# Performance work log

Measured on AMD Instinct MI355X. Metric: run time of the kernel, lower is better.

Reference implementation:

```python
"""Hybrid streaming-encoder trunk: DEPTH layers of a Griffin-style parallel-branch block.

Each layer:
  h   = RMSNorm(x)
  one combined input projection h @ w_in, columns partitioned into
      [gMLP u | gMLP v | diff-attn q | diff-attn k | diff-attn v | conv B | conv C | conv x | 3 gates]
  branch A: chunked gMLP spatial gating (128-position blocks, lower-triangular W_s per head group)
  branch B: differential attention (two softmax maps per head, learned lambda), QK-norm, ALiBi,
            block-causal 64-frame chunk mask, swept over 128-query blocks with growing key prefix
  branch C: short gated conv  B * causal_dwconv3(C * x)
  each branch projected to D_MODEL, merged by per-channel sigmoid gates, one output projection, residual
  then RMSNorm -> squared-ReLU MLP (4*D_MODEL) -> residual.
Input x: (BATCH, SEQ, D_MODEL) float32. Output: (BATCH, SEQ, D_MODEL).
Per-layer parameters are stacked on a leading DEPTH axis.
"""
import math
import jax, jax.numpy as jnp
from jax import lax
import numpy as np

D_MODEL = 1024
BATCH = 4
SEQ = 4096
DEPTH = 2

CHUNK = 64
Q_BLOCK = 128
A_WIDTH = D_MODEL // 2
A_GROUPS = 4
A_GROUP_DIM = A_WIDTH // A_GROUPS
A_BLOCK = 128
B_HEADS = 4
B_HEAD_DIM = 64
B_V_DIM = 2 * B_HEAD_DIM
B_QK = B_HEADS * 2 * B_HEAD_DIM
B_VW = B_HEADS * B_V_DIM
C_WIDTH = D_MODEL // 2
CONV_K = 3
N_BRANCH = 3
D_FF = 4 * D_MODEL
SPLIT_SIZES = [A_WIDTH, A_WIDTH, B_QK, B_QK, B_VW, C_WIDTH, C_WIDTH, C_WIDTH, N_BRANCH * D_MODEL]
N_IN = int(sum(SPLIT_SIZES))
SPLIT_IDX = [int(v) for v in np.cumsum(SPLIT_SIZES)[:-1]]
EPS = 1e-6


def rms_norm(x, w):
    xf = x.astype(jnp.float32)
    y = xf * lax.rsqrt(jnp.mean(xf * xf, axis=-1, keepdims=True) + EPS)
    return (y * w.astype(jnp.float32)).astype(x.dtype)


def alibi_slopes(n_heads):
    return 2.0 ** (-8.0 * jnp.arange(1, n_heads + 1, dtype=jnp.float32) / n_heads)


def gmlp_spatial_gating(a_u, a_v, vnorm_w, ws, bs):
    b, s, _ = a_u.shape
    u = jax.nn.gelu(a_u)
    v = rms_norm(jax.nn.gelu(a_v), vnorm_w)
    vb = v.reshape(b, s // A_BLOCK, A_BLOCK, A_GROUPS, A_GROUP_DIM)
    causal = jnp.tril(jnp.ones((A_BLOCK, A_BLOCK), dtype=ws.dtype))
    ws_c = ws * causal[None]
    sv = jnp.einsum('gts,bnsgc->bntgc', ws_c, vb) + bs.T[:, :, None]
    return u * sv.reshape(b, s, A_WIDTH)


def differential_attention(q, k, v, lam, slopes):
    s_len = q.shape[1]
    scale = B_HEAD_DIM ** -0.5
    outs = []
    for i in range(s_len // Q_BLOCK):
        kv_len = (i + 1) * Q_BLOCK
        q_blk = q[:, i * Q_BLOCK:kv_len]
        k_blk = k[:, :kv_len]
        v_blk = v[:, :kv_len]
        sc = jnp.einsum('bqhmd,bkhmd->bhmqk', q_blk, k_blk).astype(jnp.float32) * scale
        qpos = i * Q_BLOCK + jnp.arange(Q_BLOCK)
        kpos = jnp.arange(kv_len)
        dist = jnp.abs(qpos[:, None] - kpos[None, :]).astype(jnp.float32)
        bias = -slopes[:, None, None, None] * dist
        mask = (kpos[None, :] // CHUNK) <= (qpos[:, None] // CHUNK)
        p = jax.nn.softmax(jnp.where(mask, sc + bias, -jnp.inf), axis=-1)
        a = p[:, :, 0] - lam * p[:, :, 1]
        outs.append(jnp.einsum('bhqk,bkhe->bqhe', a.astype(v.dtype), v_blk))
    return jnp.concatenate(outs, axis=1)


def causal_depthwise_conv(z, w):
    kern = w.astype(z.dtype)[:, None, :]
    return lax.conv_general_dilated(z, kern, window_strides=(1,), padding=[(CONV_K - 1, 0)],
                                    dimension_numbers=('NWC', 'WIO', 'NWC'),
                                    feature_group_count=z.shape[-1])


def setup_inputs(seed: int = 0) -> dict:
    key = jax.random.key(seed)
    ks = jax.random.split(key, 24)
    L, D = DEPTH, D_MODEL
    nrm = lambda k, shape, sc: jax.random.normal(k, shape, jnp.float32) * sc
    tri = jnp.tril(jnp.ones((A_BLOCK, A_BLOCK), jnp.float32))
    return {
        "x": nrm(ks[0], (BATCH, SEQ, D), 1.0),
        "norm1_w": 1.0 + nrm(ks[1], (L, D), 0.02),
        "w_in": nrm(ks[2], (L, D, N_IN), D ** -0.5),
        "gate_b": nrm(ks[3], (L, N_BRANCH, D), 0.02),
        "a_vnorm_w": 1.0 + nrm(ks[4], (L, A_WIDTH), 0.02),
        "a_ws": nrm(ks[5], (L, A_GROUPS, A_BLOCK, A_BLOCK), 0.5 * A_BLOCK ** -0.5) * tri,
        "a_bs": 1.0 + nrm(ks[6], (L, A_GROUPS, A_BLOCK), 0.02),
        "b_qnorm_w": 1.0 + nrm(ks[7], (L, 2, B_HEAD_DIM), 0.02),
        "b_knorm_w": 1.0 + nrm(ks[8], (L, 2, B_HEAD_DIM), 0.02),
        "b_lam": nrm(ks[9], (L, 4, B_HEAD_DIM), 0.1),
        "b_subnorm_w": 1.0 + nrm(ks[10], (L, B_V_DIM), 0.02),
        "c_conv_w": nrm(ks[11], (L, CONV_K, C_WIDTH), CONV_K ** -0.5),
        "w_br_a": nrm(ks[12], (L, A_WIDTH, D), A_WIDTH ** -0.5),
        "w_br_b": nrm(ks[13], (L, B_VW, D), B_VW ** -0.5),
        "w_br_c": nrm(ks[14], (L, C_WIDTH, D), C_WIDTH ** -0.5),
        "w_out": nrm(ks[15], (L, D, D), D ** -0.5),
        "norm2_w": 1.0 + nrm(ks[16], (L, D), 0.02),
        "w_ff1": nrm(ks[17], (L, D, D_FF), D ** -0.5),
        "w_ff2": nrm(ks[18], (L, D_FF, D), D_FF ** -0.5),
    }


def reference(x, norm1_w, w_in, gate_b, a_vnorm_w, a_ws, a_bs, b_qnorm_w, b_knorm_w, b_lam,
              b_subnorm_w, c_conv_w, w_br_a, w_br_b, w_br_c, w_out, norm2_w, w_ff1, w_ff2):
    b, s, d = x.shape
    slopes = alibi_slopes(B_HEADS)
    for l in range(DEPTH):
        h = rms_norm(x, norm1_w[l])
        proj = h @ w_in[l]
        a_u, a_v, q, k, v, c_b, c_c, c_x, g_pre = jnp.split(proj, SPLIT_IDX, axis=-1)

        y_a = gmlp_spatial_gating(a_u, a_v, a_vnorm_w[l], a_ws[l], a_bs[l])

        q = rms_norm(q.reshape(b, s, B_HEADS, 2, B_HEAD_DIM), b_qnorm_w[l])
        k = rms_norm(k.reshape(b, s, B_HEADS, 2, B_HEAD_DIM), b_knorm_w[l])
        v = v.reshape(b, s, B_HEADS, B_V_DIM)
        lam_p = b_lam[l].astype(jnp.float32)
        lambda_init = 0.8 - 0.6 * math.exp(-0.3 * l)
        lam = (jnp.exp(jnp.sum(lam_p[0] * lam_p[1])) - jnp.exp(jnp.sum(lam_p[2] * lam_p[3]))
               + lambda_init)
        o = differential_attention(q, k, v, lam, slopes)
        o = rms_norm(o, b_subnorm_w[l]) * (1.0 - lambda_init)
        y_b = o.reshape(b, s, B_VW)

        y_c = c_b * causal_depthwise_conv(c_c * c_x, c_conv_w[l])

        gates = jax.nn.sigmoid((g_pre.reshape(b, s, N_BRANCH, d) + gate_b[l]).astype(jnp.float32)).astype(x.dtype)
        merged = (gates[:, :, 0] * (y_a @ w_br_a[l])
                  + gates[:, :, 1] * (y_b @ w_br_b[l])
                  + gates[:, :, 2] * (y_c @ w_br_c[l]))
        x = x + merged @ w_out[l]

        h2 = rms_norm(x, norm2_w[l])
        x = x + jnp.square(jax.nn.relu(h2 @ w_ff1[l])) @ w_ff2[l]
    return x
```

## Files before the change

kernel.hip:

```cpp
#include <hip/hip_runtime.h>
#include <hip/hip_cooperative_groups.h>
#include <cstdio>
#include <cstdint>
namespace cg = cooperative_groups;

#ifndef PROBE
#define PROBE 0
#endif
#ifndef MK_MULTI
#define MK_MULTI 0
#endif

namespace pg8 {
#define PG8_LAS __attribute__((address_space(3)))
typedef unsigned short bf16_t;
typedef short bf16x8 __attribute__((ext_vector_type(8)));
typedef float f32x4 __attribute__((ext_vector_type(4)));
typedef unsigned u32x4 __attribute__((ext_vector_type(4)));
typedef unsigned u32x2 __attribute__((ext_vector_type(2)));
constexpr int BM = 256, BK = 64, HALF = 128, HTB = HALF * BK * 2, STAGE_BYTES = 8 * HTB, NXCD = 8, WGM = 8;

__host__ __device__ __forceinline__ int lds_byte(int r, int c) { const int st = (r >> 4) * 2 + (c >> 5), rr = r & 15, cc = c & 31, ob = rr * 64 + cc * 2; return st * 1024 + (ob ^ (((ob >> 9) & 1) << 5)); }
__host__ __device__ __forceinline__ void stage_rc(int b, int& R, int& C) { const int st = b / 1024, sb = b % 1024, swz = sb ^ (((sb >> 9) & 1) << 5); R = (st >> 1) * 16 + swz / 64; C = (st & 1) * 32 + (swz % 64) / 2; }
__host__ __device__ __forceinline__ int perm32(int rho) { const int n = rho >> 4, i = rho & 15; return 8 * (i >> 2) + 4 * n + (i & 3); }
// ... 228 lines not shown
    bf16_t* PM; unsigned char* G8; const float* rowss; const float* gate_b; const float* qnw; const float* knw;
    __device__ __forceinline__ void operator()(f32x4 (&acc)[2][2][4][2], const pg8::Unit& u, int wr, int wc, int fr, int fq) const {
        const int row0 = u.pm * 256 + wr * 64 + fr;
        float rs[2][4];
#pragma unroll
        for (int ai = 0; ai < 2; ++ai)
#pragma unroll
            for (int m = 0; m < 4; ++m) rs[ai][m] = rsqrtf(rowss[row0 + ai * 128 + m * 16] * (1.f / DM) + EPS);
        const int pn = u.pn;
        if (pn < 4) {
            const int col0 = pn * 256 + wc * 32 + 8 * fq;
#pragma unroll
            for (int ai = 0; ai < 2; ++ai)
#pragma unroll
                for (int m = 0; m < 4; ++m) { bf16_t* rowp = PM + (size_t)(row0 + ai * 128 + m * 16) * NPM + col0; const float r = rs[ai][m];
#pragma unroll
                    for (int bj = 0; bj < 2; ++bj) { const f32x4 v0 = acc[ai][bj][m][0] * r, v1 = acc[ai][bj][m][1] * r; u32x4 w;
                        w.x = cvt_pk_bf16(gelu_tanh(v0[0]), gelu_tanh(v0[1])); w.y = cvt_pk_bf16(gelu_tanh(v0[2]), gelu_tanh(v0[3]));
                        w.z = cvt_pk_bf16(gelu_tanh(v1[0]), gelu_tanh(v1[1])); w.w = cvt_pk_bf16(gelu_tanh(v1[2]), gelu_tanh(v1[3]));
                        *(u32x4*)(rowp + bj * 128) = w; } }
        } else if (pn < 8) {
            const bool isq = pn < 6;
            const float* nw = (isq ? qnw : knw) + (wc & 1) * 64 + 8 * fq;
            const float extra = isq ? 0.125f * LOG2E : 1.f;
            float wv[2][8];
#pragma unroll
            for (int bj = 0; bj < 2; ++bj)
#pragma unroll
                for (int i = 0; i < 8; ++i) wv[bj][i] = nw[32 * bj + i] * extra;
            const int col0 = pn * 256 + 64 * wc + 8 * fq;
#pragma unroll
            for (int ai = 0; ai < 2; ++ai)
#pragma unroll
                for (int m = 0; m < 4; ++m) { bf16_t* rowp = PM + (size_t)(row0 + ai * 128 + m * 16) * NPM + col0; const float r = rs[ai][m];
                    f32x4 v[2][2]; float ss = 0.f;
#pragma unroll
                    for (int bj = 0; bj < 2; ++bj)
#pragma unroll
                        for (int n = 0; n < 2; ++n) { v[bj][n] = acc[ai][bj][m][n] * r; const f32x4 x = v[bj][n]; ss += (x[0] * x[0] + x[1] * x[1]) + (x[2] * x[2] + x[3] * x[3]); }
                    ss += __shfl_xor(ss, 16); ss += __shfl_xor(ss, 32);
                    const float rn = rsqrtf(ss * (1.f / 64.f) + EPS);
#pragma unroll
                    for (int bj = 0; bj < 2; ++bj) { const f32x4 v0 = v[bj][0] * rn, v1 = v[bj][1] * rn; u32x4 w;
                        w.x = cvt_pk_bf16(v0[0] * wv[bj][0], v0[1] * wv[bj][1]); w.y = cvt_pk_bf16(v0[2] * wv[bj][2], v0[3] * wv[bj][3]);
                        w.z = cvt_pk_bf16(v1[0] * wv[bj][4], v1[1] * wv[bj][5]); w.w = cvt_pk_bf16(v1[2] * wv[bj][6], v1[3] * wv[bj][7]);
                        *(u32x4*)(rowp + bj * 32) = w; } }
        } else if (pn < 16) {
            const int col0 = pn * 256 + wc * 32 + 8 * fq;
#pragma unroll
            for (int ai = 0; ai < 2; ++ai)
#pragma unroll
                for (int m = 0; m < 4; ++m) { bf16_t* rowp = PM + (size_t)(row0 + ai * 128 + m * 16) * NPM + col0; const float r = rs[ai][m];
#pragma unroll
                    for (int bj = 0; bj < 2; ++bj) { const f32x4 v0 = acc[ai][bj][m][0] * r, v1 = acc[ai][bj][m][1] * r; u32x4 w;
                        w.x = cvt_pk_bf16(v0[0], v0[1]); w.y = cvt_pk_bf16(v0[2], v0[3]); w.z = cvt_pk_bf16(v1[0], v1[1]); w.w = cvt_pk_bf16(v1[2], v1[3]);
                        *(u32x4*)(rowp + bj * 128) = w; } }
        } else {
            const int col0 = (pn - 16) * 256 + wc * 32 + 8 * fq;
            f32x4 bv[2][2];
#pragma unroll
            for (int bj = 0; bj < 2; ++bj)
#pragma unroll
                for (int n = 0; n < 2; ++n) bv[bj][n] = *(const f32x4*)(gate_b + col0 + bj * 128 + 4 * n);
#pragma unroll
            for (int ai = 0; ai < 2; ++ai)
#pragma unroll
                for (int m = 0; m < 4; ++m) { unsigned char* rowp = G8 + (size_t)(row0 + ai * 128 + m * 16) * NG + col0; const float r = rs[ai][m];
#pragma unroll
                    for (int bj = 0; bj < 2; ++bj) { unsigned q[8];
#pragma unroll
                        for (int n = 0; n < 2; ++n)
#pragma unroll
                            for (int e = 0; e < 4; ++e) { const float gx = sigmoidf(acc[ai][bj][m][n][e] * r + bv[bj][n][e]); q[4 * n + e] = (unsigned)__builtin_fminf(gx * 256.f, 255.f); }
                        u32x2 w; w.x = q[0] | (q[1] << 8) | (q[2] << 16) | (q[3] << 24); w.y = q[4] | (q[5] << 8) | (q[6] << 16) | (q[7] << 24);
                        *(u32x2*)(rowp + bj * 128) = w; } }
        }
    }
};

struct EpiBranch {
    static constexpr bool PERM = true, ACCUM = true;
    bf16_t* O; const unsigned char* G8;
    __device__ __forceinline__ void operator()(f32x4 (&acc)[2][2][4][2], const pg8::Unit& u, int wr, int wc, int fr, int fq) const {
        const int row0 = u.pm * 256 + wr * 64 + fr, col0 = u.pn * 256 + wc * 32 + 8 * fq, j = u.j;
#pragma unroll
        for (int ai = 0; ai < 2; ++ai)
#pragma unroll
            for (int m = 0; m < 4; ++m) { const size_t row = (size_t)(row0 + ai * 128 + m * 16);
#pragma unroll
                for (int bj = 0; bj < 2; ++bj) {
                    const u32x2 ga = *(const u32x2*)(G8 + row * NG + j * 1024 + col0 + bj * 128);
                    float f[8];
#pragma unroll
                    for (int e = 0; e < 4; ++e) { f[e] = g8f((ga.x >> (8 * e)) & 0xffu); f[4 + e] = g8f((ga.y >> (8 * e)) & 0xffu); }
                    if (j < 2) {
                        const u32x2 gb = *(const u32x2*)(G8 + row * NG + (j + 1) * 1024 + col0 + bj * 128);
#pragma unroll
                        for (int e = 0; e < 4; ++e) { f[e] *= __builtin_amdgcn_rcpf(g8f((gb.x >> (8 * e)) & 0xffu)); f[4 + e] *= __builtin_amdgcn_rcpf(g8f((gb.y >> (8 * e)) & 0xffu)); }
                    }
#pragma unroll
                    for (int e = 0; e < 4; ++e) { acc[ai][bj][m][0][e] *= f[e]; acc[ai][bj][m][1][e] *= f[4 + e]; }
                    if (j == 2) { const f32x4 v0 = acc[ai][bj][m][0], v1 = acc[ai][bj][m][1]; u32x4 w;
                        w.x = cvt_pk_bf16(v0[0], v0[1]); w.y = cvt_pk_bf16(v0[2], v0[3]); w.z = cvt_pk_bf16(v1[0], v1[1]); w.w = cvt_pk_bf16(v1[2], v1[3]);
                        *(u32x4*)(O + row * DM + col0 + bj * 128) = w; }
                } }
    }
};

struct EpiResid {
    static constexpr bool PERM = false, ACCUM = false;
    const float* xin; float* xout; bf16_t* xb; float* rowss;
    __device__ __forceinline__ void operator()(f32x4 (&acc)[2][2][4][2], const pg8::Unit& u, int wr, int wc, int fr, int fq) const {
        const int row0 = u.pm * 256 + wr * 64 + fr, col0 = u.pn * 256 + wc * 32 + 4 * fq;
#pragma unroll
        for (int ai = 0; ai < 2; ++ai)
#pragma unroll
            for (int m = 0; m < 4; ++m) { const int row = row0 + ai * 128 + m * 16; const size_t off = (size_t)row * DM + col0; float ss = 0.f;
#pragma unroll
                for (int bj = 0; bj < 2; ++bj)
#pragma unroll
                    for (int n = 0; n < 2; ++n) { const size_t o = off + bj * 128 + n * 16; const f32x4 x = *(const f32x4*)(xin + o) + acc[ai][bj][m][n];
                        *(f32x4*)(xout + o) = x;
                        if (xb) { u32x2 w; w.x = cvt_pk_bf16(x[0], x[1]); w.y = cvt_pk_bf16(x[2], x[3]); *(u32x2*)(xb + o) = w; ss += (x[0] * x[0] + x[1] * x[1]) + (x[2] * x[2] + x[3] * x[3]); } }
                if (xb) { ss += __shfl_xor(ss, 16); ss += __shfl_xor(ss, 32); if (fq == 0) atomicAdd(rowss + row, ss); } }
    }
};

struct EpiFF1 {
    static constexpr bool PERM = true, ACCUM = false;
    bf16_t* O; const float* rowss;
    __device__ __forceinline__ void operator()(f32x4 (&acc)[2][2][4][2], const pg8::Unit& u, int wr, int wc, int fr, int fq) const {
        const int row0 = u.pm * 256 + wr * 64 + fr, col0 = u.pn * 256 + wc * 32 + 8 * fq;
#pragma unroll
        for (int ai = 0; ai < 2; ++ai)
#pragma unroll
            for (int m = 0; m < 4; ++m) { const int row = row0 + ai * 128 + m * 16; const float r = rsqrtf(rowss[row] * (1.f / DM) + EPS); bf16_t* rowp = O + (size_t)row * FF + col0;
#pragma unroll
                for (int bj = 0; bj < 2; ++bj) { f32x4 v0 = acc[ai][bj][m][0] * r, v1 = acc[ai][bj][m][1] * r;
#pragma unroll
                    for (int e = 0; e < 4; ++e) { const float a = __builtin_fmaxf(v0[e], 0.f), b = __builtin_fmaxf(v1[e], 0.f); v0[e] = a * a; v1[e] = b * b; }
                    u32x4 w; w.x = cvt_pk_bf16(v0[0], v0[1]); w.y = cvt_pk_bf16(v0[2], v0[3]); w.z = cvt_pk_bf16(v1[0], v1[1]); w.w = cvt_pk_bf16(v1[2], v1[3]);
                    *(u32x4*)(rowp + bj * 128) = w; } }
    }
};

template <bool INPERM>
__device__ __forceinline__ void transpose_item(const float* W, const float* kscale, int K, int N, bf16_t* WT, LAS float* scr, int item, int lane) {
    const int nblk = N / 32, kb = item / nblk, nb = item % nblk, k0 = 64 * kb, n0 = 32 * nb;
#pragma unroll 8
    for (int i = 0; i < 32; ++i) { const int kk = 2 * i + (lane >> 5); float v = W[(size_t)(k0 + kk) * N + n0 + (lane & 31)]; if (kscale) v *= kscale[k0 + kk]; scr[kk * 33 + (lane & 31)] = v; }
    asm volatile("s_waitcnt lgkmcnt(0)" ::: "memory");
    const int c = lane & 7;
    const int r0 = INPERM ? inproj_phys(n0) : n0;
#pragma unroll
    for (int j = 0; j < 4; ++j) { const int n = (lane >> 3) + 8 * j; const LAS float* s = scr + (8 * c) * 33 + n;
        u32x4 o; o.x = cvt_pk_bf16(s[0 * 33], s[1 * 33]); o.y = cvt_pk_bf16(s[2 * 33], s[3 * 33]); o.z = cvt_pk_bf16(s[4 * 33], s[5 * 33]); o.w = cvt_pk_bf16(s[6 * 33], s[7 * 33]);
        *(u32x4*)(WT + (size_t)(r0 + n) * K + k0 + 8 * c) = o; }
    asm volatile("s_waitcnt lgkmcnt(0)" ::: "memory");
}
constexpr int IT_WIN = 16 * 224, IT_BR = 8 * 32, IT_OUT = 16 * 32, IT_F1 = 16 * 128, IT_F2 = 64 * 32;
__device__ __forceinline__ void convert_region_a(const Args& a, int l, LAS unsigned char* lds, int gw, int ngw, int wave, int lane) {
    LAS float* scr = (LAS float*)(lds + wave * 16384);
    unsigned char* ws = a.ws;
    constexpr int NIT = IT_WIN + 3 * IT_BR + IT_OUT;
    for (int it = gw; it < NIT; it += ngw) {
        int r = it;
        if (r < IT_WIN) { transpose_item<true>(a.in[2] + (size_t)l * DM * NIN, a.in[1] + l * DM, DM, NIN, (bf16_t*)(ws + WS_WIN), scr, r, lane); continue; } r -= IT_WIN;
        if (r < 3 * IT_BR) { const int j = r / IT_BR; transpose_item<false>(a.in[12 + j] + (size_t)l * 512 * DM, nullptr, 512, DM, (bf16_t*)(ws + WS_WBR + j * MiB), scr, r % IT_BR, lane); continue; } r -= 3 * IT_BR;
        transpose_item<false>(a.in[15] + (size_t)l * DM * DM, nullptr, DM, DM, (bf16_t*)(ws + WS_WOUT), scr, r, lane);
    }
}
__device__ __forceinline__ void convert_region_b(const Args& a, int l, LAS unsigned char* lds, int gw, int ngw, int wave, int lane) {
    LAS float* scr = (LAS float*)(lds + wave * 16384);
    unsigned char* ws = a.ws;
    constexpr int NIT = IT_F1 + IT_F2;
    for (int it = gw; it < NIT; it += ngw) {
        int r = it;
        if (r < IT_F1) { transpose_item<false>(a.in[17] + (size_t)l * DM * FF, a.in[16] + l * DM, DM, FF, (bf16_t*)(ws + WS_WF1), scr, r, lane); continue; } r -= IT_F1;
        transpose_item<false>(a.in[18] + (size_t)l * FF * DM, nullptr, FF, DM, (bf16_t*)(ws + WS_WF2), scr, r, lane);
    }
}

namespace att {
typedef short bf16x8 __attribute__((ext_vector_type(8)));
typedef short s16x4 __attribute__((ext_vector_type(4)));
typedef short v4i16_t __attribute__((ext_vector_type(4)));
typedef float f32x16 __attribute__((ext_vector_type(16)));
typedef float f32x2_t __attribute__((ext_vector_type(2))); typedef __bf16 bf16x2_t __attribute__((ext_vector_type(2)));
__device__ __forceinline__ unsigned cvtpk_s(float lo, float hi) { f32x2_t v = {lo, hi}; bf16x2_t b = __builtin_convertvector(v, bf16x2_t); return __builtin_bit_cast(unsigned, b); }
__device__ __forceinline__ s16x4 vtr(const LAS unsigned char* p) { return __builtin_bit_cast(s16x4, __builtin_amdgcn_ds_read_tr16_b64_v4i16((LAS v4i16_t*)p)); }
constexpr int KSTR = 144, VSTR = 320, KMAP = 64 * KSTR, V_OFF = 2 * KMAP, BUF = V_OFF + 64 * VSTR;
__device__ __forceinline__ bf16x8 pack8(const f32x16& p, int o) {
    u32x4 w; w.x = cvtpk_s(p[o], p[o + 1]); w.y = cvtpk_s(p[o + 2], p[o + 3]); w.z = cvtpk_s(p[o + 4], p[o + 5]); w.w = cvtpk_s(p[o + 6], p[o + 7]); return __builtin_bit_cast(bf16x8, w); }

__device__ __forceinline__ void attn_unit(bf16_t* PM, bf16_t* obase, int opitch, int b, int h, int qb, float lam, float post, const float* subw, LAS unsigned char* lds, int tid) {
    const int lane = tid & 63, wid = __builtin_amdgcn_readfirstlane(tid >> 6), r32 = lane & 31, hi = lane >> 5, m = wid >> 2, qs = wid & 3;
    const int qpos = 128 * qb + 32 * qs + r32;
    bf16_t* base = PM + (size_t)b * SEQ * NPM;
    bf16_t* qrow = base + (size_t)qpos * NPM + C_Q + h * 128;
    bf16_t* orow = obase + (size_t)(b * SEQ + qpos) * opitch + h * 128;
    bf16x8 qr[4];
#pragma unroll
    for (int d0 = 0; d0 < 4; ++d0) qr[d0] = *(const bf16x8*)(qrow + m * 64 + d0 * 16 + hi * 8);
    const int NT = 2 * (qb + 1), my_nt = (qs < 2) ? NT - 1 : NT;
    const float sl2 = __builtin_amdgcn_exp2f(-2.f * (float)(h + 1)) * LOG2E;
    const bf16_t* gk = base + (size_t)(tid >> 3) * NPM + C_K + h * 128 + (tid & 7) * 8;
    const bf16_t* gv = base + (size_t)(tid >> 4) * NPM + C_V + h * 128 + (tid & 15) * 8;
    const int lk = (tid >> 3) * KSTR + (tid & 7) * 16, lv = V_OFF + (tid >> 4) * VSTR + (tid & 15) * 16;
    u32x4 st0, st1, st2, st3;
#define ATT_LOAD(t) do { const size_t ro = (size_t)(t) * 64 * NPM; st0 = *(const u32x4*)(gk + ro); st1 = *(const u32x4*)(gk + ro + 64); st2 = *(const u32x4*)(gv + ro); st3 = *(const u32x4*)(gv + ro + (size_t)32 * NPM); } while (0)
#define ATT_STORE(bufp) do { *(LAS u32x4*)((bufp) + lk) = st0; *(LAS u32x4*)((bufp) + KMAP + lk) = st1; *(LAS u32x4*)((bufp) + lv) = st2; *(LAS u32x4*)((bufp) + lv + 32 * VSTR) = st3; } while (0)
    __syncthreads();
    ATT_LOAD(0); ATT_STORE(lds);
    __syncthreads();
    f32x16 OT[4];
#pragma unroll
    for (int eb = 0; eb < 4; ++eb)
#pragma unroll
        for (int r = 0; r < 16; ++r) OT[eb][r] = 0.f;
    float mrun = -1e30f, lsum = 0.f;
    for (int t = 0; t < NT; ++t) {
        LAS unsigned char* buf = lds + (t & 1) * BUF;
        if (t + 1 < NT) ATT_LOAD(t + 1);
        if (t < my_nt) {
            const LAS unsigned char* kp = buf + m * KMAP + r32 * KSTR + hi * 16;
            f32x16 p0, p1;
#pragma unroll
            for (int r = 0; r < 16; ++r) { p0[r] = 0.f; p1[r] = 0.f; }
#pragma unroll
            for (int d0 = 0; d0 < 4; ++d0) {
                const bf16x8 ka = *(const LAS bf16x8*)(kp + d0 * 32), kb2 = *(const LAS bf16x8*)(kp + 32 * KSTR + d0 * 32);
                p0 = __builtin_amdgcn_mfma_f32_32x32x16_bf16(ka, qr[d0], p0, 0, 0, 0);
                p1 = __builtin_amdgcn_mfma_f32_32x32x16_bf16(kb2, qr[d0], p1, 0, 0, 0);
            }
            const float dq = (float)(qpos - 64 * t - 4 * hi);
            float mt = -1e30f;
#pragma unroll
            for (int r = 0; r < 16; ++r) { const float c = (float)((r & 3) + 8 * (r >> 2));
                p0[r] = __builtin_fmaf(-sl2, __builtin_fabsf(dq - c), p0[r]); p1[r] = __builtin_fmaf(-sl2, __builtin_fabsf(dq - (c + 32.f)), p1[r]);
                mt = __builtin_fmaxf(mt, __builtin_fmaxf(p0[r], p1[r])); }
            mt = __builtin_fmaxf(mt, __shfl_xor(mt, 32));
            const float mnew = __builtin_fmaxf(mrun, mt);
            if (__any(mnew > mrun)) {
                const float alpha = __builtin_amdgcn_exp2f(mrun - mnew); lsum *= alpha;
#pragma unroll
                for (int eb = 0; eb < 4; ++eb)
#pragma unroll
                    for (int r = 0; r < 16; ++r) OT[eb][r] *= alpha;
                mrun = mnew;
            }
            float sacc = 0.f;
#pragma unroll
            for (int r = 0; r < 16; ++r) { p0[r] = __builtin_amdgcn_exp2f(p0[r] - mrun); p1[r] = __builtin_amdgcn_exp2f(p1[r] - mrun); sacc += p0[r] + p1[r]; }
            lsum += sacc;
            bf16x8 pf[4]; pf[0] = pack8(p0, 0); pf[1] = pack8(p0, 8); pf[2] = pack8(p1, 0); pf[3] = pack8(p1, 8);
            const LAS unsigned char* vp = buf + V_OFF + (4 * hi + ((lane & 15) >> 2)) * VSTR + ((lane >> 4) & 1) * 32 + (lane & 3) * 8;
#pragma unroll
            for (int s4 = 0; s4 < 4; ++s4)
#pragma unroll
                for (int eb = 0; eb < 4; ++eb) {
                    const s16x4 vlo = vtr(vp + (16 * s4) * VSTR + eb * 64), vhi = vtr(vp + (16 * s4 + 8) * VSTR + eb * 64);
                    const bf16x8 vf = (bf16x8){vlo[0], vlo[1], vlo[2], vlo[3], vhi[0], vhi[1], vhi[2], vhi[3]};
                    OT[eb] = __builtin_amdgcn_mfma_f32_32x32x16_bf16(vf, pf[s4], OT[eb], 0, 0, 0);
                }
        }
        if (t + 1 < NT) ATT_STORE(lds + ((t + 1) & 1) * BUF);
        __syncthreads();
    }
#undef ATT_LOAD
#undef ATT_STORE
    lsum += __shfl_xor(lsum, 32);
    const float inv = 1.f / lsum;
#pragma unroll
    for (int eb = 0; eb < 4; ++eb)
#pragma unroll
        for (int r = 0; r < 16; ++r) OT[eb][r] *= inv;
    LAS float* X = (LAS float*)(lds + qs * 16384) + lane;
    if (m == 1) {
#pragma unroll
        for (int eb = 0; eb < 4; ++eb)
#pragma unroll
            for (int r = 0; r < 16; ++r) X[(eb * 16 + r) * 64] = OT[eb][r];
    }
    __syncthreads();
    if (m == 0) {
        float ss = 0.f;
#pragma unroll
        for (int eb = 0; eb < 4; ++eb)
#pragma unroll
            for (int r = 0; r < 16; ++r) { const float o = OT[eb][r] - lam * X[(eb * 16 + r) * 64]; OT[eb][r] = o; ss += o * o; }
        ss += __shfl_xor(ss, 32);
        const float rn = rsqrtf(ss * (1.f / 128.f) + EPS) * post;
#pragma unroll
        for (int eb = 0; eb < 4; ++eb)
#pragma unroll
            for (int rg = 0; rg < 4; ++rg) { const int e = 32 * eb + 8 * rg + 4 * hi; const f32x4 w4 = *(const f32x4*)(subw + e);
                u32x2 w; w.x = cvtpk_s(OT[eb][4 * rg] * rn * w4[0], OT[eb][4 * rg + 1] * rn * w4[1]); w.y = cvtpk_s(OT[eb][4 * rg + 2] * rn * w4[2], OT[eb][4 * rg + 3] * rn * w4[3]);
                *(u32x2*)(orow + e) = w; }
    }
}
}

__device__ __forceinline__ void gmlp_unit(bf16_t* PM, bf16_t* obase, int opitch, const float* vnw, const float* ws_g, const float* bs_g, int rowbase, int g, LAS unsigned char* lds, int tid) {
    LAS float* Vt = (LAS float*)lds; LAS float* Wsl = (LAS float*)(lds + 65536);
    __syncthreads();
    {
        const int row = tid >> 2, part = tid & 3;
        const bf16_t* rp = PM + (size_t)(rowbase + row) * NPM + C_AV;
        float ss = 0.f;
#pragma unroll
        for (int i = 0; i < 16; ++i) { const u32x4 w = *(const u32x4*)(rp + part * 128 + i * 8);
            const float a0 = bf_lo(w.x), a1 = bf_hi(w.x), a2 = bf_lo(w.y), a3 = bf_hi(w.y), a4 = bf_lo(w.z), a5 = bf_hi(w.z), a6 = bf_lo(w.w), a7 = bf_hi(w.w);
            ss += (a0 * a0 + a1 * a1) + (a2 * a2 + a3 * a3) + (a4 * a4 + a5 * a5) + (a6 * a6 + a7 * a7); }
        ss += __shfl_xor(ss, 1); ss += __shfl_xor(ss, 2);
        const float r = rsqrtf(ss * (1.f / 512.f) + EPS);
        const int c0 = part * 32;
#pragma unroll
        for (int i = 0; i < 4; ++i) { const u32x4 w = *(const u32x4*)(rp + g * 128 + c0 + i * 8); const float* nw = vnw + g * 128 + c0 + i * 8;
            f32x4 lo, hi; lo[0] = bf_lo(w.x) * r * nw[0]; lo[1] = bf_hi(w.x) * r * nw[1]; lo[2] = bf_lo(w.y) * r * nw[2]; lo[3] = bf_hi(w.y) * r * nw[3];
            hi[0] = bf_lo(w.z) * r * nw[4]; hi[1] = bf_hi(w.z) * r * nw[5]; hi[2] = bf_lo(w.w) * r * nw[6]; hi[3] = bf_hi(w.w) * r * nw[7];
            *(LAS f32x4*)(Vt + row * 128 + c0 + i * 8) = lo; *(LAS f32x4*)(Vt + row * 128 + c0 + i * 8 + 4) = hi; }
#pragma unroll 4
        for (int i = 0; i < 8; ++i) { const int e4 = (i * 512 + tid) * 4, t = e4 >> 7, s = e4 & 127; f32x4 w = *(const f32x4*)(ws_g + e4);
#pragma unroll
            for (int e = 0; e < 4; ++e) if (s + e > t) w[e] = 0.f;
            *(LAS f32x4*)(Wsl + e4) = w; }
    }
    __syncthreads();
    const int c = tid & 127, tg = tid >> 7;
    float acc[32];
#pragma unroll
    for (int i = 0; i < 32; ++i) acc[i] = 0.f;
    const int smax = 32 * (tg + 1);
    for (int s = 0; s < smax; s += 4) {
        const float v0 = Vt[s * 128 + c], v1 = Vt[(s + 1) * 128 + c], v2 = Vt[(s + 2) * 128 + c], v3 = Vt[(s + 3) * 128 + c];
#pragma unroll
        for (int i = 0; i < 32; ++i) { const f32x4 w = *(const LAS f32x4*)(Wsl + (32 * tg + i) * 128 + s); acc[i] += (w[0] * v0 + w[1] * v1) + (w[2] * v2 + w[3] * v3); }
    }
#pragma unroll
    for (int i = 0; i < 32; ++i) { const int t = 32 * tg + i; bf16_t* p = PM + (size_t)(rowbase + t) * NPM + C_AU + g * 128 + c;
        const float uu = __uint_as_float((unsigned)(*p) << 16); const float y = uu * (acc[i] + bs_g[t]);
        obase[(size_t)(rowbase + t) * opitch + g * 128 + c] = (bf16_t)(cvt_pk_bf16(y, 0.f) & 0xffffu); }
}

__device__ __forceinline__ void conv_items(bf16_t* PM, const float* cw, int gtid, int gthreads) {
    for (int idx = gtid; idx < M * 64; idx += gthreads) {
        const int row = idx >> 6, c0 = (idx & 63) * 8, spos = row & (SEQ - 1);
        bf16_t* rp = PM + (size_t)row * NPM;
        float z[3][8];
#pragma unroll
        for (int j = 0; j < 3; ++j) { const int dt = 2 - j;
            if (spos >= dt) { const u32x4 a = *(const u32x4*)(rp - (size_t)dt * NPM + C_CC + c0), b = *(const u32x4*)(rp - (size_t)dt * NPM + C_CX + c0);
                z[j][0] = bf_lo(a.x) * bf_lo(b.x); z[j][1] = bf_hi(a.x) * bf_hi(b.x); z[j][2] = bf_lo(a.y) * bf_lo(b.y); z[j][3] = bf_hi(a.y) * bf_hi(b.y);
                z[j][4] = bf_lo(a.z) * bf_lo(b.z); z[j][5] = bf_hi(a.z) * bf_hi(b.z); z[j][6] = bf_lo(a.w) * bf_lo(b.w); z[j][7] = bf_hi(a.w) * bf_hi(b.w);
            } else {
#pragma unroll
                for (int e = 0; e < 8; ++e) z[j][e] = 0.f; } }
        const u32x4 cb = *(const u32x4*)(rp + C_CB + c0);
        float y[8];
#pragma unroll
        for (int e = 0; e < 8; ++e) y[e] = cw[c0 + e] * z[0][e] + cw[512 + c0 + e] * z[1][e] + cw[1024 + c0 + e] * z[2][e];
        u32x4 w; w.x = cvt_pk_bf16(bf_lo(cb.x) * y[0], bf_hi(cb.x) * y[1]); w.y = cvt_pk_bf16(bf_lo(cb.y) * y[2], bf_hi(cb.y) * y[3]);
        w.z = cvt_pk_bf16(bf_lo(cb.z) * y[4], bf_hi(cb.z) * y[5]); w.w = cvt_pk_bf16(bf_lo(cb.w) * y[6], bf_hi(cb.w) * y[7]);
        *(u32x4*)(rp + C_CB + c0) = w;
    }
}

constexpr int N_PHASES = 1 + 6 * DEPTH;
__global__ void __launch_bounds__(NWAVES * 64, 2) fwd_kernel(Args args) {
    extern __shared__ __attribute__((aligned(16))) unsigned char lds_raw[];
    LAS unsigned char* lds = (LAS unsigned char*)lds_raw;
    const int G = gridDim.x, bx = blockIdx.x, ngw = G * NWAVES, gthreads = G * NWAVES * 64;
#define TIDS() int tid_ = threadIdx.x; asm volatile("" : "+v"(tid_)); const int tid = tid_, lane = tid & 63, wave = __builtin_amdgcn_readfirstlane(tid >> 6), gw = bx * NWAVES + wave, gtid = bx * (NWAVES * 64) + tid; (void)lane; (void)gw; (void)gtid
    unsigned char* ws = args.ws;
    float* ROWSS = (float*)(ws + WS_CTL);
    bf16_t* XB = (bf16_t*)(ws + WS_XB); bf16_t* PM = (bf16_t*)(ws + WS_PM); bf16_t* XBM = (bf16_t*)(ws + WS_PM); bf16_t* HB = (bf16_t*)(ws + WS_HB);
    unsigned char* G8 = ws + WS_G8;
    const int lo = args.ph_lo, hi = args.ph_hi;
#if !MK_MULTI
    cg::grid_group grid = cg::this_grid();
    volatile LAS unsigned* bst = (volatile LAS unsigned*)(lds + RING_BYTES + 512);
    if (threadIdx.x < 2) bst[threadIdx.x] = 0u;
    __syncthreads();
    const XcdBarrier xbar = xcd_barrier_post((unsigned*)(ws + WS_BAR), bst);
#define SEAM(ph) do { if ((ph) + 1 < hi) { if ((ph) == 0) grid.sync(); else xcd_barrier(xbar); if (PROBE == 6) { xcd_barrier(xbar); xcd_barrier(xbar); } } } while (0)
#else
#define SEAM(ph) do { } while (0)
#endif
#define IN(k) (lo <= (k) && (k) < hi)

    if (IN(0)) {
        TIDS();
        for (int rep = 0; rep < (PROBE == 1 ? 2 : 1); ++rep) {
        convert_region_a(args, 0, lds, gw, ngw, wave, lane);
        convert_region_b(args, 0, lds, gw, ngw, wave, lane); }
        const float* x = args.in[0];
        for (int r = gw; r < M; r += ngw) {
            const f32x4* xr = (const f32x4*)(x + (size_t)r * DM) + lane; u32x2* o = (u32x2*)(XB + (size_t)r * DM) + lane; float s = 0.f;
#pragma unroll
            for (int j = 0; j < 4; ++j) { const f32x4 v = xr[64 * j]; s += (v[0] * v[0] + v[1] * v[1]) + (v[2] * v[2] + v[3] * v[3]); u32x2 w; w.x = cvt_pk_bf16(v[0], v[1]); w.y = cvt_pk_bf16(v[2], v[3]); o[64 * j] = w; }
            s = wave_sum(s); if (lane == 0) ROWSS[r] = s;
        }
        SEAM(0);
    }
    for (int l = 0; l < DEPTH; ++l) {
        const int pb = 1 + 6 * l;
        const float* xres_in = (l == 0) ? args.in[0] : args.out;
        if (IN(pb + 0)) {
            pg8::Gemm g{XB, (const bf16_t*)(ws + WS_WIN), DM, DM, 0, 0, 0}; pg8::StaticOrder S; S.init(M, NIN, G, bx);
            EpiInProj E{PM, G8, ROWSS + (size_t)(2 * l) * M, args.in[3] + l * NG, args.in[7] + l * 128, args.in[8] + l * 128};
            pg8::gemm_phase<EpiInProj, pg8::StaticOrder>(lds, g, S, E);
#if PROBE == 2
            pg8::gemm_phase<EpiInProj, pg8::StaticOrder>(lds, g, S, E);
#endif
            SEAM(pb + 0);
        }
        if (IN(pb + 1)) {
            TIDS();
            if (l == 1) convert_region_b(args, 1, lds, gw, ngw, wave, lane);
            const float* lp = args.in[9] + l * 256;
            const float sa = wave_sum(lp[lane] * lp[64 + lane]), sb = wave_sum(lp[128 + lane] * lp[192 + lane]);
            const float lam_init = 0.8f - 0.6f * expf(-0.3f * (float)l);
            const float lam = expf(sa) - expf(sb) + lam_init;
#if PROBE == 4
            for (int pi = bx; pi < 256; pi += G) { const int bh = pi >> 4, sq = pi & 15;
                att::attn_unit(PM, XB, DM, bh >> 2, bh & 3, 31 - sq, lam, 1.f - lam_init, args.in[10] + l * 128, lds, tid);
                att::attn_unit(PM, XB, DM, bh >> 2, bh & 3, sq, lam, 1.f - lam_init, args.in[10] + l * 128, lds, tid); }
#endif
            for (int pi = bx; pi < 256; pi += G) { const int bh = pi >> 4, sq = pi & 15;
                att::attn_unit(PM, PM + C_Q, NPM, bh >> 2, bh & 3, 31 - sq, lam, 1.f - lam_init, args.in[10] + l * 128, lds, tid);
                att::attn_unit(PM, PM + C_Q, NPM, bh >> 2, bh & 3, sq, lam, 1.f - lam_init, args.in[10] + l * 128, lds, tid); }
#if PROBE == 5
            for (int uu = bx; uu < 512; uu += G) { const int g4 = uu & 3, blk = uu >> 2;
                gmlp_unit(PM, XB, DM, args.in[4] + l * 512, args.in[5] + (size_t)(l * 4 + g4) * 16384, args.in[6] + (l * 4 + g4) * 128, blk * 128, g4, lds, tid); }
#endif
            for (int uu = bx; uu < 512; uu += G) { const int g4 = uu & 3, blk = uu >> 2;
                gmlp_unit(PM, PM + C_AU, NPM, args.in[4] + l * 512, args.in[5] + (size_t)(l * 4 + g4) * 16384, args.in[6] + (l * 4 + g4) * 128, blk * 128, g4, lds, tid); }
            conv_items(PM, args.in[11] + l * 1536, gtid, gthreads);
            SEAM(pb + 1);
        }
        if (IN(pb + 2)) {
            pg8::Gemm g{PM + C_AU, (const bf16_t*)(ws + WS_WBR), NPM, 512, (size_t)(C_Q - C_AU) * 2, (size_t)(C_CB - C_AU) * 2, MiB}; pg8::StaticOrder S; S.init(M, DM, G, bx, 3);
            EpiBranch E{XB, G8};
            pg8::gemm_phase<EpiBranch, pg8::StaticOrder>(lds, g, S, E);
#if PROBE == 7
            pg8::gemm_phase<EpiBranch, pg8::StaticOrder>(lds, g, S, E);
#endif
            SEAM(pb + 2);
        }
        if (IN(pb + 3)) {
            pg8::Gemm g{XB, (const bf16_t*)(ws + WS_WOUT), DM, DM, 0, 0, 0}; pg8::StaticOrder S; S.init(M, DM, G, bx);
            EpiResid E{xres_in, args.out, XBM, ROWSS + (size_t)(2 * l + 1) * M};
            pg8::gemm_phase<EpiResid, pg8::StaticOrder>(lds, g, S, E);
            SEAM(pb + 3);
        }
        if (IN(pb + 4)) {
            if (l == 0) { TIDS(); convert_region_a(args, 1, lds, gw, ngw, wave, lane); }
            __syncthreads();
            pg8::Gemm g{XBM, (const bf16_t*)(ws + WS_WF1), DM, DM, 0, 0, 0}; pg8::StaticOrder S; S.init(M, FF, G, bx);
            EpiFF1 E{HB, ROWSS + (size_t)(2 * l + 1) * M};
            pg8::gemm_phase<EpiFF1, pg8::StaticOrder>(lds, g, S, E);
#if PROBE == 3
            pg8::gemm_phase<EpiFF1, pg8::StaticOrder>(lds, g, S, E);
#endif
            SEAM(pb + 4);
        }
        if (IN(pb + 5)) {
            pg8::Gemm g{HB, (const bf16_t*)(ws + WS_WF2), FF, FF, 0, 0, 0}; pg8::StaticOrder S; S.init(M, DM, G, bx);
            EpiResid E{args.out, args.out, (l + 1 < DEPTH) ? XB : nullptr, ROWSS + (size_t)(2 * l + 2 < 4 ? 2 * l + 2 : 0) * M};
            pg8::gemm_phase<EpiResid, pg8::StaticOrder>(lds, g, S, E);
            SEAM(pb + 5);
        }
    }
#undef IN
#undef SEAM
}

extern "C" void kernel_launch(void* const* d_in, const int* in_sizes, int n_in, void* d_out, int out_size, void* d_ws, size_t ws_size, hipStream_t stream) {
    static int grid = 0;
    if (grid == 0) {
        if (n_in != 19 || in_sizes[0] != M * DM || out_size != M * DM || ws_size < WS_END) { fprintf(stderr, "kernel_launch: unexpected shapes / workspace (%d inputs, ws %zu)\n", n_in, ws_size); grid = -1; return; }
        int dev = 0, cus = 0, per_cu = 0;
        if (hipGetDevice(&dev) != hipSuccess || hipDeviceGetAttribute(&cus, hipDeviceAttributeMultiprocessorCount, dev) != hipSuccess) { grid = -1; return; }
        if (hipFuncSetAttribute((const void*)fwd_kernel, hipFuncAttributeMaxDynamicSharedMemorySize, LDS_BYTES) != hipSuccess) { fprintf(stderr, "kernel_launch: hipFuncSetAttribute failed\n"); grid = -1; return; }
        if (hipOccupancyMaxActiveBlocksPerMultiprocessor(&per_cu, (const void*)fwd_kernel, NWAVES * 64, LDS_BYTES) != hipSuccess || per_cu < 1) { fprintf(stderr, "kernel_launch: occupancy query says %d blocks per CU\n", per_cu); grid = -1; return; }
        grid = cus;
    }
    if (grid < 0) return;
    (void)hipMemsetAsync((char*)d_ws + WS_CTL, 0, CTL_BYTES, stream);
    Args a{};
    for (int i = 0; i < 19; ++i) a.in[i] = (const float*)d_in[i];
    a.out = (float*)d_out; a.ws = (unsigned char*)d_ws;
#if MK_MULTI
    for (int p = 0; p < N_PHASES; ++p) { a.ph_lo = p; a.ph_hi = p + 1; hipLaunchKernelGGL(fwd_kernel, dim3(grid), dim3(NWAVES * 64), LDS_BYTES, stream, a); }
#else
    a.ph_lo = 0; a.ph_hi = N_PHASES;
    void* kargs[] = {&a};
    hipError_t e = hipLaunchCooperativeKernel((const void*)fwd_kernel, dim3(grid), dim3(NWAVES * 64), kargs, LDS_BYTES, stream);
    if (e != hipSuccess) fprintf(stderr, "kernel_launch: cooperative launch failed: %s (grid %d)\n", hipGetErrorString(e), grid);
#endif
}
```

Baseline: 2.063 ms.

## Compute gMLP spatial-gating block product with bf16 MFMA instead of scalar FMA

Replaces the per-thread fp32 scalar triangular matmul in the gMLP spatial gating unit with 32x32x16 bf16 MFMA instructions. V and the masked W_s tile are now stored in LDS as bf16 with padded strides, V is read through a transposing LDS load, and the work per wave is balanced by pairing triangular row blocks. The output epilogue writes packed bf16 pairs. The aim is to remove a large fp32 ALU cost, at the price of bf16 rounding of V and W_s where the old path kept fp32.

```diff
diff --git a/kernel.hip b/kernel.hip
--- a/kernel.hip
+++ b/kernel.hip
@@ -554,7 +554,8 @@
 }
 
 __device__ __forceinline__ void gmlp_unit(bf16_t* PM, bf16_t* obase, int opitch, const float* vnw, const float* ws_g, const float* bs_g, int rowbase, int g, LAS unsigned char* lds, int tid) {
-    LAS float* Vt = (LAS float*)lds; LAS float* Wsl = (LAS float*)(lds + 65536);
+    constexpr int VSTR = 320, WSTR = 272, W_OFF = 128 * VSTR;
+    const int lane = tid & 63, wid = __builtin_amdgcn_readfirstlane(tid >> 6), r32 = lane & 31, hi = lane >> 5;
     __syncthreads();
     {
         const int row = tid >> 2, part = tid & 3;
@@ -569,30 +570,41 @@
         const int c0 = part * 32;
 #pragma unroll
         for (int i = 0; i < 4; ++i) { const u32x4 w = *(const u32x4*)(rp + g * 128 + c0 + i * 8); const float* nw = vnw + g * 128 + c0 + i * 8;
-            f32x4 lo, hi; lo[0] = bf_lo(w.x) * r * nw[0]; lo[1] = bf_hi(w.x) * r * nw[1]; lo[2] = bf_lo(w.y) * r * nw[2]; lo[3] = bf_hi(w.y) * r * nw[3];
-            hi[0] = bf_lo(w.z) * r * nw[4]; hi[1] = bf_hi(w.z) * r * nw[5]; hi[2] = bf_lo(w.w) * r * nw[6]; hi[3] = bf_hi(w.w) * r * nw[7];
-            *(LAS f32x4*)(Vt + row * 128 + c0 + i * 8) = lo; *(LAS f32x4*)(Vt + row * 128 + c0 + i * 8 + 4) = hi; }
-#pragma unroll 4
-        for (int i = 0; i < 8; ++i) { const int e4 = (i * 512 + tid) * 4, t = e4 >> 7, s = e4 & 127; f32x4 w = *(const f32x4*)(ws_g + e4);
-#pragma unroll
-            for (int e = 0; e < 4; ++e) if (s + e > t) w[e] = 0.f;
-            *(LAS f32x4*)(Wsl + e4) = w; }
+            const f32x4 n0 = *(const f32x4*)nw, n1 = *(const f32x4*)(nw + 4); u32x4 o;
+            o.x = att::cvtpk_s(bf_lo(w.x) * r * n0[0], bf_hi(w.x) * r * n0[1]); o.y = att::cvtpk_s(bf_lo(w.y) * r * n0[2], bf_hi(w.y) * r * n0[3]);
+            o.z = att::cvtpk_s(bf_lo(w.z) * r * n1[0], bf_hi(w.z) * r * n1[1]); o.w = att::cvtpk_s(bf_lo(w.w) * r * n1[2], bf_hi(w.w) * r * n1[3]);
+            *(LAS u32x4*)(lds + row * VSTR + (c0 + i * 8) * 2) = o; }
+#pragma unroll
+        for (int i = 0; i < 4; ++i) { const int e8 = (i * 512 + tid) * 8, t = e8 >> 7, s0 = e8 & 127; f32x4 a = *(const f32x4*)(ws_g + e8), b = *(const f32x4*)(ws_g + e8 + 4);
+#pragma unroll
+            for (int e = 0; e < 4; ++e) { if (s0 + e > t) a[e] = 0.f; if (s0 + 4 + e > t) b[e] = 0.f; }
+            u32x4 o; o.x = att::cvtpk_s(a[0], a[1]); o.y = att::cvtpk_s(a[2], a[3]); o.z = att::cvtpk_s(b[0], b[1]); o.w = att::cvtpk_s(b[2], b[3]);
+            *(LAS u32x4*)(lds + W_OFF + t * WSTR + s0 * 2) = o; }
     }
     __syncthreads();
-    const int c = tid & 127, tg = tid >> 7;
-    float acc[32];
-#pragma unroll
-    for (int i = 0; i < 32; ++i) acc[i] = 0.f;
-    const int smax = 32 * (tg + 1);
-    for (int s = 0; s < smax; s += 4) {
-        const float v0 = Vt[s * 128 + c], v1 = Vt[(s + 1) * 128 + c], v2 = Vt[(s + 2) * 128 + c], v3 = Vt[(s + 3) * 128 + c];
-#pragma unroll
-        for (int i = 0; i < 32; ++i) { const f32x4 w = *(const LAS f32x4*)(Wsl + (32 * tg + i) * 128 + s); acc[i] += (w[0] * v0 + w[1] * v1) + (w[2] * v2 + w[3] * v3); }
-    }
-#pragma unroll
-    for (int i = 0; i < 32; ++i) { const int t = 32 * tg + i; bf16_t* p = PM + (size_t)(rowbase + t) * NPM + C_AU + g * 128 + c;
-        const float uu = __uint_as_float((unsigned)(*p) << 16); const float y = uu * (acc[i] + bs_g[t]);
-        obase[(size_t)(rowbase + t) * opitch + g * 128 + c] = (bf16_t)(cvt_pk_bf16(y, 0.f) & 0xffffu); }
+    const int cb = wid & 3;
+    const LAS unsigned char* vp = lds + (8 * hi + ((lane & 15) >> 2)) * VSTR + (32 * cb + 16 * ((lane >> 4) & 1) + 4 * (lane & 3)) * 2;
+#pragma unroll
+    for (int pass = 0; pass < 2; ++pass) {
+        const int tb = pass == 0 ? (wid >> 2) : 3 - (wid >> 2);
+        att::f32x16 acc;
+#pragma unroll
+        for (int r = 0; r < 16; ++r) acc[r] = 0.f;
+        const LAS unsigned char* wp = lds + W_OFF + (32 * tb + r32) * WSTR + hi * 16;
+        const int nk = 2 * (tb + 1);
+        for (int kk = 0; kk < nk; ++kk) {
+            const att::s16x4 vlo = att::vtr(vp + (16 * kk) * VSTR), vhi = att::vtr(vp + (16 * kk + 4) * VSTR);
+            const att::bf16x8 A = (att::bf16x8){vlo[0], vlo[1], vlo[2], vlo[3], vhi[0], vhi[1], vhi[2], vhi[3]};
+            const att::bf16x8 B = *(const LAS att::bf16x8*)(wp + kk * 32);
+            acc = __builtin_amdgcn_mfma_f32_32x32x16_bf16(A, B, acc, 0, 0, 0);
+        }
+        const int t = 32 * tb + r32; const float bsv = bs_g[t];
+#pragma unroll
+        for (int rg = 0; rg < 4; ++rg) { const int c = 32 * cb + 8 * rg + 4 * hi;
+            const u32x2 uu = *(const u32x2*)(PM + (size_t)(rowbase + t) * NPM + C_AU + g * 128 + c);
+            u32x2 o; o.x = att::cvtpk_s(bf_lo(uu.x) * (acc[4 * rg] + bsv), bf_hi(uu.x) * (acc[4 * rg + 1] + bsv)); o.y = att::cvtpk_s(bf_lo(uu.y) * (acc[4 * rg + 2] + bsv), bf_hi(uu.y) * (acc[4 * rg + 3] + bsv));
+            *(u32x2*)(obase + (size_t)(rowbase + t) * opitch + g * 128 + c) = o; }
+    }
 }
 
 __device__ __forceinline__ void conv_items(bf16_t* PM, const float* cw, int gtid, int gthreads) {
```

After: 1.900 ms. -7.9%, faster.
